# Performance work log

Hardware: AMD Instinct MI355X
Metric: run time of the kernel (lower is better)

## Reference

```python
import math
import jax, jax.numpy as jnp
from jax import lax

D_MODEL = 1024
BATCH = 32
SEQ = 256
DEPTH = 2
DEC_BATCH = 2
DEC_SEQ = 1024
PAST_LEN = 256

GRID_W = 64
MLA_HEADS = 4
MLA_NOPE = 64
MLA_ROPE = 32
MLA_V = 64
MLA_Q_LORA = 256
MLA_KV_LORA = 128
W_MLA = MLA_HEADS * MLA_V
W_CONV = 256
CONV_K = 3
DIFF_HEADS = 4
DIFF_QK = 64
DIFF_V = 2 * DIFF_QK
W_DIFF = DIFF_HEADS * DIFF_V
D_MIX = W_MLA + W_CONV + W_DIFF
IN_SIZES = (MLA_Q_LORA, MLA_KV_LORA, MLA_ROPE,
            W_CONV, W_CONV, W_CONV,
            DIFF_HEADS * 2 * DIFF_QK, DIFF_HEADS * 2 * DIFF_QK, W_DIFF,
            D_MIX)
D_IN = sum(IN_SIZES)
ROPE_THETA = 10000.0
Q_BLOCK = 128
EPS = 1e-6


def _split_offsets():
    acc, offs = 0, []
    for s in IN_SIZES[:-1]:
        acc += s
        offs.append(acc)
    return offs


def rmsnorm(x, g):
    xf = x.astype(jnp.float32)
    y = xf * lax.rsqrt(jnp.mean(xf * xf, axis=-1, keepdims=True) + EPS)
    return (y * g.astype(jnp.float32)).astype(x.dtype)


def grid_positions(n):
    rows = n // GRID_W
    row = jnp.broadcast_to(jnp.arange(rows)[:, None], (rows, GRID_W)).reshape(n)
    col = jnp.broadcast_to(jnp.arange(GRID_W)[None, :], (rows, GRID_W)).reshape(n)
    return row, col


def axial_tables(n, rot_dim):
    half = rot_dim // 2
    inv = ROPE_THETA ** (-(jnp.arange(0, half, 2, dtype=jnp.float32) / half))
    row, col = grid_positions(n)
    ang_r = row.astype(jnp.float32)[:, None] * inv
    ang_c = col.astype(jnp.float32)[:, None] * inv
    ang = jnp.concatenate([ang_r, ang_r, ang_c, ang_c], axis=-1)
    return jnp.cos(ang), jnp.sin(ang)


def _rot_half_axial(x):
    half = x.shape[-1] // 2
    q = half // 2
    xr, xc = x[..., :half], x[..., half:]
    rh = lambda t: jnp.concatenate([-t[..., q:], t[..., :q]], axis=-1)
    return jnp.concatenate([rh(xr), rh(xc)], axis=-1)


def apply_rope(x, cos, sin):
    xf = x.astype(jnp.float32)
    return (xf * cos + _rot_half_axial(xf) * sin).astype(x.dtype)


def map_query_blocks(f, q):
    b, n = q.shape[:2]
    nb = n // Q_BLOCK
    qb = q.reshape((b, nb, Q_BLOCK) + q.shape[2:]).swapaxes(0, 1)
    out = lax.map(f, qb)
    return out.swapaxes(0, 1).reshape((b, n) + out.shape[3:])


def mla_branch(c_q, c_kv, k_rope, q_norm, w_uq, kv_norm, w_ukv, rope, ctx):
    b, n = c_q.shape[:2]
    q = (rmsnorm(c_q, q_norm) @ w_uq).reshape(b, n, MLA_HEADS, MLA_NOPE + MLA_ROPE)
    ckv = rmsnorm(c_kv, kv_norm)
    if rope is not None:
        cos, sin = rope
        q = jnp.concatenate([q[..., :MLA_NOPE],
                             apply_rope(q[..., MLA_NOPE:], cos[:, None, :], sin[:, None, :])], axis=-1)
        k_rope_pos = apply_rope(k_rope, cos, sin)
    else:
        k_rope_pos = k_rope
    ckv_all, krope_all = ckv, k_rope_pos
    if ctx is not None:
        ckv_ctx, krope_ctx = ctx
        ckv_all = jnp.concatenate([ckv_ctx.astype(ckv.dtype), ckv], axis=1)
        krope_all = jnp.concatenate([krope_ctx.astype(k_rope_pos.dtype), k_rope_pos], axis=1)
    m = ckv_all.shape[1]
    kv = (ckv_all @ w_ukv).reshape(b, m, MLA_HEADS, MLA_NOPE + MLA_V)
    k_nope, v = kv[..., :MLA_NOPE], kv[..., MLA_NOPE:]
    scale = (MLA_NOPE + MLA_ROPE) ** -0.5
    k_nope_f = k_nope.astype(jnp.float32)
    krope_f = krope_all.astype(jnp.float32)

    def blk(qb):
        qf = qb.astype(jnp.float32)
        s = (jnp.einsum('bqhd,bkhd->bhqk', qf[..., :MLA_NOPE], k_nope_f)
             + jnp.einsum('bqhr,bkr->bhqk', qf[..., MLA_NOPE:], krope_f))
        p = jax.nn.softmax(s * scale, axis=-1)
        return jnp.einsum('bhqk,bkhd->bqhd', p.astype(v.dtype), v)

    o = map_query_blocks(blk, q).reshape(b, n, W_MLA)
    return o, ckv, k_rope


def conv_branch(bg, cg, xc, conv_w):
    u = cg * xc
    n = u.shape[1]
    pad = CONV_K // 2
    up = jnp.pad(u, ((0, 0), (pad, pad), (0, 0)))
    y = sum(up[:, j:j + n] * conv_w[j] for j in range(CONV_K))
    return bg * y


def diff_branch(q, k, v, lam, subln, lambda_init, rope, ctx):
    b, n = q.shape[:2]
    q = q.reshape(b, n, DIFF_HEADS, 2, DIFF_QK)
    k = k.reshape(b, n, DIFF_HEADS, 2, DIFF_QK)
    v = v.reshape(b, n, DIFF_HEADS, DIFF_V)
    k_ctx_out = k
    if rope is not None:
        cos, sin = rope
        cq, sq = cos[:, None, None, :], sin[:, None, None, :]
        q = apply_rope(q, cq, sq)
        k = apply_rope(k, cq, sq)
    k_all, v_all = k, v
    if ctx is not None:
        k_ctx, v_ctx = ctx
        k_all = jnp.concatenate([k_ctx.astype(k.dtype), k], axis=1)
        v_all = jnp.concatenate([v_ctx.astype(v.dtype), v], axis=1)
    lf = lam.astype(jnp.float32)
    lam_full = jnp.exp(jnp.sum(lf[0] * lf[1])) - jnp.exp(jnp.sum(lf[2] * lf[3])) + lambda_init
    k_f = k_all.astype(jnp.float32)
    scale = DIFF_QK ** -0.5

    def blk(qb):
        s = jnp.einsum('bqhad,bkhad->bhaqk', qb.astype(jnp.float32), k_f) * scale
        p = jax.nn.softmax(s, axis=-1)
        a = p[:, :, 0] - lam_full * p[:, :, 1]
        return jnp.einsum('bhqk,bkhe->bqhe', a.astype(v_all.dtype), v_all)

    o = map_query_blocks(blk, q)
    o = rmsnorm(o, subln) * (1.0 - lambda_init)
    return o.reshape(b, n, W_DIFF), k_ctx_out, v


def trunk_layer(x, cond, layer_idx, p, rope_mla, rope_diff, ctx):
    mod = jax.nn.silu(cond) @ p['ada_w'] + p['ada_b']
    shift, scale, gate = jnp.split(mod, 3, axis=-1)
    h = rmsnorm(x, p['norm_g']) * (1.0 + scale) + shift
    parts = jnp.split(h @ p['w_in'], _split_offsets(), axis=-1)
    c_q, c_kv, k_rope, cb, cc, cx, dq, dk, dv, z = parts
    if ctx is None:
        ctx_mla, ctx_diff = None, None
    else:
        ctx_mla, ctx_diff = (ctx[0], ctx[1]), (ctx[2], ctx[3])
    o_mla, ckv, kr = mla_branch(c_q, c_kv, k_rope, p['q_norm'], p['w_uq'], p['kv_norm'], p['w_ukv'],
                                rope_mla, ctx_mla)
    o_conv = conv_branch(cb, cc, cx, p['conv_w'])
    lambda_init = 0.8 - 0.6 * math.exp(-0.3 * layer_idx)
    o_diff, k_d, v_d = diff_branch(dq, dk, dv, p['lam'], p['subln'], lambda_init, rope_diff, ctx_diff)
    mix = jnp.concatenate([o_mla, o_conv, o_diff], axis=-1) * jax.nn.silu(z)
    x = x + gate * (mix @ p['w_out'])
    return x, (ckv, kr, k_d, v_d)


def setup_inputs(seed: int = 0) -> dict:
    key = jax.random.key(seed)
    ks = jax.random.split(key, 24)
    f32 = jnp.float32
    nrm = lambda k, shape, s: jax.random.normal(k, shape, f32) * s
    gain = lambda k, shape: 1.0 + 0.1 * jax.random.normal(k, shape, f32)
    return {
        "x_prompt": nrm(ks[0], (BATCH, SEQ, D_MODEL), 1.0),
        "x_sample": nrm(ks[1], (DEC_BATCH, DEC_SEQ, D_MODEL), 1.0),
        "c": nrm(ks[2], (DEC_BATCH, D_MODEL), 1.0),
        "cache_mla_ckv": nrm(ks[3], (DEC_BATCH, DEPTH, PAST_LEN, MLA_KV_LORA), 1.0),
        "cache_mla_krope": nrm(ks[4], (DEC_BATCH, DEPTH, PAST_LEN, MLA_ROPE), 1.0),
        "cache_diff_k": nrm(ks[5], (DEC_BATCH, DEPTH, PAST_LEN, DIFF_HEADS, 2, DIFF_QK), 1.0),
        "cache_diff_v": nrm(ks[6], (DEC_BATCH, DEPTH, PAST_LEN, DIFF_HEADS, DIFF_V), 1.0),
        "c_ctx": nrm(ks[7], (D_MODEL,), 1.0),
        "norm_g": gain(ks[8], (DEPTH, D_MODEL)),
        "ada_w": nrm(ks[9], (DEPTH, D_MODEL, 3 * D_MODEL), D_MODEL ** -0.5),
        "ada_b": nrm(ks[10], (DEPTH, 3 * D_MODEL), 0.02),
        "w_in": nrm(ks[11], (DEPTH, D_MODEL, D_IN), D_MODEL ** -0.5),
        "mla_q_norm": gain(ks[12], (DEPTH, MLA_Q_LORA)),
        "w_uq": nrm(ks[13], (DEPTH, MLA_Q_LORA, MLA_HEADS * (MLA_NOPE + MLA_ROPE)), MLA_Q_LORA ** -0.5),
        "mla_kv_norm": gain(ks[14], (DEPTH, MLA_KV_LORA)),
        "w_ukv": nrm(ks[15], (DEPTH, MLA_KV_LORA, MLA_HEADS * (MLA_NOPE + MLA_V)), MLA_KV_LORA ** -0.5),
        "conv_w": nrm(ks[16], (DEPTH, CONV_K, W_CONV), CONV_K ** -0.5),
        "diff_lambda": nrm(ks[17], (DEPTH, 4, DIFF_QK), 0.1),
        "diff_subln": gain(ks[18], (DEPTH, DIFF_V)),
        "w_out": nrm(ks[19], (DEPTH, D_MIX, D_MODEL), D_MIX ** -0.5),
        "final_norm": gain(ks[20], (D_MODEL,)),
    }


def reference(x_prompt, x_sample, c, cache_mla_ckv, cache_mla_krope, cache_diff_k, cache_diff_v,
              c_ctx, norm_g, ada_w, ada_b, w_in, mla_q_norm, w_uq, mla_kv_norm, w_ukv,
              conv_w, diff_lambda, diff_subln, w_out, final_norm):
    n_lat = x_sample.shape[1]
    rope_mla = axial_tables(n_lat, MLA_ROPE)
    rope_diff = axial_tables(n_lat, DIFF_QK)
    cond_ctx = c_ctx[None, None, :]
    cond_lat = c[:, None, :]
    h_ctx, h_lat = x_prompt, x_sample
    ckvs, krs, dks, dvs = [], [], [], []
    for l in range(DEPTH):
        p = dict(norm_g=norm_g[l], ada_w=ada_w[l], ada_b=ada_b[l], w_in=w_in[l],
                 q_norm=mla_q_norm[l], w_uq=w_uq[l], kv_norm=mla_kv_norm[l], w_ukv=w_ukv[l],
                 conv_w=conv_w[l], lam=diff_lambda[l], subln=diff_subln[l], w_out=w_out[l])
        h_ctx, (ckv, kr, dk, dv) = trunk_layer(h_ctx, cond_ctx, l, p, None, None, None)
        ckvs.append(ckv)
        krs.append(kr)
        dks.append(dk)
        dvs.append(dv)
        ctx = (cache_mla_ckv[:, l], cache_mla_krope[:, l], cache_diff_k[:, l], cache_diff_v[:, l])
        h_lat, _ = trunk_layer(h_lat, cond_lat, l, p, rope_mla, rope_diff, ctx)
    y_prompt = rmsnorm(h_ctx, final_norm)
    y_sample = rmsnorm(h_lat, final_norm)
    return (y_prompt, y_sample, jnp.stack(ckvs, axis=1), jnp.stack(krs, axis=1),
            jnp.stack(dks, axis=1), jnp.stack(dvs, axis=1))
```

## Files before the change

kernel.hip:

```cpp
#include <hip/hip_runtime.h>
#include <hip/hip_cooperative_groups.h>
#include <cstdio>
namespace cg = cooperative_groups;

typedef unsigned short bf16_t;
typedef short bf16x8 __attribute__((ext_vector_type(8)));
typedef float f32x2 __attribute__((ext_vector_type(2)));
typedef float f32x4 __attribute__((ext_vector_type(4)));
typedef float f32x16 __attribute__((ext_vector_type(16)));
typedef unsigned u32x2 __attribute__((ext_vector_type(2)));
typedef unsigned u32x4 __attribute__((ext_vector_type(4)));
typedef __bf16 bf16x2_t __attribute__((ext_vector_type(2)));

#ifndef REP
#define REP -1
#endif
#define DI __device__ __forceinline__
#define MFMA16(a, b, c) __builtin_amdgcn_mfma_f32_16x16x32_bf16((a), (b), (c), 0, 0, 0)
#define MFMA32(a, b, c) __builtin_amdgcn_mfma_f32_32x32x16_bf16((a), (b), (c), 0, 0, 0)

#define XCD_BAR_WORDS 3456
constexpr int NCTX = 8192, NTOK = 10240, NP = 3840;
constexpr float EPS = 1e-6f;
constexpr float QSCALE_M = 0.14724444602590306f;
constexpr float QSCALE_D = 0.18033688011112042f;
constexpr size_t OUT_CKV = 10485760, OUT_KR = 12582912, OUT_DK = 13107200, OUT_DV = 21495808;

__constant__ float INV16[16] = {1.000000000e+00f, 5.623413324e-01f, 3.162277639e-01f, 1.778279394e-01f, 1.000000015e-01f, 5.623413250e-02f, 3.162277490e-02f, 1.778279431e-02f,
                                9.999999776e-03f, 5.623413250e-03f, 3.162277630e-03f, 1.778279431e-03f, 1.000000047e-03f, 5.623413017e-04f, 3.162277571e-04f, 1.778279402e-04f};
__constant__ float INV8[8] = {1.000000000e+00f, 3.162277639e-01f, 1.000000015e-01f, 3.162277490e-02f, 9.999999776e-03f, 3.162277630e-03f, 1.000000047e-03f, 3.162277571e-04f};

constexpr size_t al256(size_t x) { return (x + 255) & ~(size_t)255; }
constexpr size_t OFF_bar = 0;
constexpr size_t OFF_WinT = OFF_bar + al256(XCD_BAR_WORDS * 4);
constexpr size_t OFF_WoutT = OFF_WinT + al256((size_t)2 * NP * 1024 * 2);
constexpr size_t OFF_WuqT = OFF_WoutT + al256((size_t)2 * 1024 * 1024 * 2);
constexpr size_t OFF_WukvTf = OFF_WuqT + al256((size_t)2 * 384 * 256 * 2);
constexpr size_t OFF_WukvT = OFF_WukvTf + al256((size_t)2 * 512 * 128 * 2);
constexpr size_t OFF_mod = OFF_WukvT + al256((size_t)2 * 512 * 128 * 2);
constexpr size_t OFF_ssq_q = OFF_mod + al256((size_t)2 * 3 * 3072 * 4);
constexpr size_t OFF_ssq_kv = OFF_ssq_q + al256((size_t)2 * NTOK * 4);
constexpr size_t OFF_ssq_x = OFF_ssq_kv + al256((size_t)2 * NTOK * 4);
constexpr size_t OFF_bw = OFF_ssq_x + al256((size_t)3 * NTOK * 4);
constexpr size_t OFF_ropeD = OFF_bw + al256((size_t)2 * 3 * NP * 4);
constexpr size_t OFF_ropeM = OFF_ropeD + al256(2048 * 4);
constexpr size_t OFF_wq = OFF_ropeM + al256(1024 * 4);
constexpr size_t OFF_hbuf = OFF_wq + al256(256);
constexpr size_t OFF_cq = OFF_hbuf + al256((size_t)NTOK * 1024 * 2);
constexpr size_t OFF_ckvraw = OFF_cq + al256((size_t)NTOK * 256 * 2);
constexpr size_t OFF_cckv = OFF_ckvraw + al256((size_t)NTOK * 128 * 2);
constexpr size_t OFF_convb = OFF_cckv + al256((size_t)2 * 512 * 128 * 2);
constexpr size_t OFF_dq = OFF_convb + al256((size_t)NTOK * 768 * 2);
constexpr size_t OFF_zs = OFF_dq + al256((size_t)NTOK * 512 * 2);
constexpr size_t OFF_qm = OFF_zs + al256((size_t)NTOK * 1024 * 2);
constexpr size_t OFF_KmC = OFF_qm + al256((size_t)NTOK * 384 * 2);
constexpr size_t OFF_KmL = OFF_KmC + al256((size_t)32 * 4 * 256 * 96 * 2);
constexpr size_t OFF_VmC = OFF_KmL + al256((size_t)2 * 983040 * 2);
constexpr size_t OFF_VmL = OFF_VmC + al256((size_t)32 * 4 * 64 * 256 * 2);
constexpr size_t OFF_KdC = OFF_VmL + al256((size_t)2 * 655360 * 2);
constexpr size_t OFF_KdL = OFF_KdC + al256((size_t)32 * 4 * 2 * 256 * 64 * 2);
constexpr size_t OFF_VdC = OFF_KdL + al256((size_t)2 * 1310720 * 2);
constexpr size_t OFF_VdL = OFF_VdC + al256((size_t)32 * 4 * 128 * 256 * 2);
constexpr size_t OFF_mix = OFF_VdL + al256((size_t)2 * 1310720 * 2);
constexpr size_t OFF_xbuf = OFF_mix + al256((size_t)NTOK * 1024 * 2);
constexpr size_t WS_TOTAL = OFF_xbuf + al256((size_t)NTOK * 1024 * 4);

struct Params {
  const float *x_prompt, *x_sample, *c, *cache_ckv, *cache_krope, *cache_dk, *cache_dv, *c_ctx;
  const float *norm_g, *ada_w, *ada_b, *w_in, *q_norm, *w_uq, *kv_norm, *w_ukv, *conv_w, *lam, *subln, *w_out, *final_norm;
  float* out;
  char* ws;
  DI unsigned* bar() const { return (unsigned*)(ws + OFF_bar); }
  DI bf16_t* WinT() const { return (bf16_t*)(ws + OFF_WinT); }
  DI bf16_t* WoutT() const { return (bf16_t*)(ws + OFF_WoutT); }
  DI bf16_t* WuqT() const { return (bf16_t*)(ws + OFF_WuqT); }
  DI bf16_t* WukvTf() const { return (bf16_t*)(ws + OFF_WukvTf); }
  DI bf16_t* WukvT() const { return (bf16_t*)(ws + OFF_WukvT); }
  DI float* mod() const { return (float*)(ws + OFF_mod); }
  DI float* ssq_q() const { return (float*)(ws + OFF_ssq_q); }
  DI float* ssq_kv() const { return (float*)(ws + OFF_ssq_kv); }
  DI float* ssq_x() const { return (float*)(ws + OFF_ssq_x); }
  DI float* bw() const { return (float*)(ws + OFF_bw); }
  DI float* ropeD() const { return (float*)(ws + OFF_ropeD); }
  DI float* ropeM() const { return (float*)(ws + OFF_ropeM); }
  DI int* wq() const { return (int*)(ws + OFF_wq); }
  DI bf16_t* hbuf() const { return (bf16_t*)(ws + OFF_hbuf); }
  DI bf16_t* cq() const { return (bf16_t*)(ws + OFF_cq); }
  DI bf16_t* ckvraw() const { return (bf16_t*)(ws + OFF_ckvraw); }
  DI bf16_t* cckv() const { return (bf16_t*)(ws + OFF_cckv); }
  DI bf16_t* convb() const { return (bf16_t*)(ws + OFF_convb); }
  DI bf16_t* dq() const { return (bf16_t*)(ws + OFF_dq); }
  DI bf16_t* zs() const { return (bf16_t*)(ws + OFF_zs); }
  DI bf16_t* qm() const { return (bf16_t*)(ws + OFF_qm); }
  DI bf16_t* KmC() const { return (bf16_t*)(ws + OFF_KmC); }
  DI bf16_t* KmL() const { return (bf16_t*)(ws + OFF_KmL); }
  DI bf16_t* VmC() const { return (bf16_t*)(ws + OFF_VmC); }
  DI bf16_t* VmL() const { return (bf16_t*)(ws + OFF_VmL); }
  DI bf16_t* KdC() const { return (bf16_t*)(ws + OFF_KdC); }
  DI bf16_t* KdL() const { return (bf16_t*)(ws + OFF_KdL); }
  DI bf16_t* VdC() const { return (bf16_t*)(ws + OFF_VdC); }
  DI bf16_t* VdL() const { return (bf16_t*)(ws + OFF_VdL); }
  DI bf16_t* mix() const { return (bf16_t*)(ws + OFF_mix); }
  DI float* xbuf() const { return (float*)(ws + OFF_xbuf); }
};

DI unsigned pk2(float a, float b) {
  f32x2 v = {a, b};
  bf16x2_t r = __builtin_convertvector(v, bf16x2_t);
  return __builtin_bit_cast(unsigned, r);
}
DI float bflo(unsigned u) { return __uint_as_float(u << 16); }
DI float bfhi(unsigned u) { return __uint_as_float(u & 0xffff0000u); }
DI bf16_t f2bf(float a) { return (bf16_t)(pk2(a, 0.f) & 0xffffu); }
DI float shx(float v, int o, int lane) { return __int_as_float(__builtin_amdgcn_ds_bpermute((lane ^ o) << 2, __float_as_int(v))); }
DI float wave_sum(float v, int lane) {
#pragma unroll
  for (int o = 32; o >= 1; o >>= 1) v += shx(v, o, lane);
  return v;
}
DI int opaque_tid() { int t = threadIdx.x; asm volatile("" : "+v"(t)); return t; }
DI int opaque_bid() { int b = blockIdx.x; asm volatile("" : "+s"(b)); return b; }
DI int rope_perm(int P) { return (P & 7) | ((P & 8) << 1) | ((P & 16) >> 1); }


#define XB_TMO      128
#define XB_XCNT(j)  (256  + 64 * (j))
#define XB_XSUB(j)  (1280 + 64 * (j))
#define XB_XGEN(j)  (2304 + 64 * (j))
#define XB_TOP      3328
#define XB_TOPGEN   3392
#define XB_SPIN_CAP (1u << 18)
DI unsigned xb_ld(unsigned* p)              { return __hip_atomic_load(p, __ATOMIC_RELAXED, __HIP_MEMORY_SCOPE_AGENT); }
DI unsigned xb_add(unsigned* p, unsigned v) { return __hip_atomic_fetch_add(p, v, __ATOMIC_RELAXED, __HIP_MEMORY_SCOPE_AGENT); }
DI unsigned xb_xcc_id() { return (unsigned)__builtin_amdgcn_s_getreg((3 << 11) | 20) & 0xFu; }
#define XB_SPIN(cond, bar) do { unsigned _sp = 0; while (cond) { __builtin_amdgcn_s_sleep(1); \
    if ((++_sp & 255u) == 0u) { if (xb_ld(&(bar)[XB_TMO])) break; if (_sp > XB_SPIN_CAP) { atomicAdd(&(bar)[XB_TMO], 1u); break; } } } } while (0)
#define LAS __attribute__((address_space(3)))
struct XcdBarrier { unsigned* bar; unsigned x; volatile LAS unsigned* st; };
DI XcdBarrier xcd_barrier_post(unsigned* bar, volatile LAS unsigned* st) {
  XcdBarrier b; b.bar = bar; b.x = xb_xcc_id(); b.st = st;
  if (threadIdx.x == 0) (void)xb_add(&bar[XB_XCNT(b.x)], 1u);
  return b;
}
DI void xcd_barrier_complete(unsigned* bar, unsigned x, unsigned& nloc, unsigned& nx) {
  const unsigned G = gridDim.x * gridDim.y * gridDim.z;
  unsigned sum, cnt, mine, sp = 0u;
  for (;;) {
    sum = 0u; cnt = 0u; mine = 0u;
#pragma unroll
    for (unsigned j = 0; j < 16; ++j) { const unsigned c = xb_ld(&bar[XB_XCNT(j)]); sum += c; cnt += (c > 0u) ? 1u : 0u; mine = (j == x) ? c : mine; }
    if (sum == G) break;
    __builtin_amdgcn_s_sleep(1);
    if ((++sp & 255u) == 0u) { if (xb_ld(&bar[XB_TMO])) break; if (sp > XB_SPIN_CAP) { atomicAdd(&bar[XB_TMO], 1u); break; } }
  }
  nloc = mine > 0u ? mine : 1u; nx = cnt > 0u ? cnt : 1u;
}
DI void xcd_barrier(const XcdBarrier& b) {
  asm volatile("s_waitcnt vmcnt(0)" ::: "memory");
  __syncthreads();
  if (threadIdx.x == 0) {
    unsigned* bar = b.bar;
    __builtin_amdgcn_s_waitcnt(0);
    unsigned nloc = b.st[0], nx = b.st[1];
    if (nloc == 0u) { xcd_barrier_complete(bar, b.x, nloc, nx); b.st[0] = nloc; b.st[1] = nx; }
    const unsigned old = xb_add(&bar[XB_XSUB(b.x)], 1u);
    const unsigned gen = old / nloc;
    if (old + 1u == (gen + 1u) * nloc) {
      __builtin_amdgcn_fence(__ATOMIC_RELEASE, "agent");
      asm volatile("s_waitcnt vmcnt(0)" ::: "memory");
      const unsigned og = xb_add(&bar[XB_TOP], 1u);
      const unsigned tg = og / nx;
      if (og + 1u == (tg + 1u) * nx) xb_add(&bar[XB_TOPGEN], 1u);
      else XB_SPIN(xb_ld(&bar[XB_TOPGEN]) == tg, bar);
      __builtin_amdgcn_fence(__ATOMIC_ACQUIRE, "agent");
      xb_add(&bar[XB_XGEN(b.x)], 1u);
      asm volatile("s_waitcnt vmcnt(0)" ::: "memory");
    } else {
      XB_SPIN(xb_ld(&bar[XB_XGEN(b.x)]) == gen, bar);
      __builtin_amdgcn_fence(__ATOMIC_ACQUIRE, "agent");
      asm volatile("s_waitcnt vmcnt(0)" ::: "memory");
    }
  }
  __syncthreads();
}

struct ColMapIn { DI int operator()(int n) const { if (n < 384) return n; if (n < 3712) return n + 32; if (n < 3744) return 384 + rope_perm(n - 3712); return -1; } };
struct ColMapId { DI int operator()(int n) const { return n; } };
struct ColMapUq { DI int operator()(int n) const { int h = n / 96, c = n - h * 96; if (c >= 64) c = 64 + rope_perm(c - 64); return h * 96 + c; } };

template <class CM>
DI void tconv_tile(const float* __restrict__ src, int ldsrc, bf16_t* __restrict__ dst, int K, int n0, int k0, const float* __restrict__ kscale, CM cm, float* sm, int tid) {
  const int tq = tid & 15, ty = tid >> 4;
  const int sc = cm(n0 + tq * 4);
  f32x4 v[4];
#pragma unroll
  for (int i = 0; i < 4; ++i) {
    const int kk = ty + i * 16;
    v[i] = (f32x4){0.f, 0.f, 0.f, 0.f};
    if (sc >= 0) v[i] = *(const f32x4*)(src + (size_t)(k0 + kk) * ldsrc + sc);
  }
#pragma unroll
  for (int i = 0; i < 4; ++i) {
    const int kk = ty + i * 16;
    const float s = kscale ? kscale[k0 + kk] : 1.f;
#pragma unroll
    for (int j = 0; j < 4; ++j) sm[kk * 65 + tq * 4 + j] = v[i][j] * s;
  }
  __syncthreads();
  const int kc = tid & 7, nn = tid >> 3;
#pragma unroll
  for (int ps = 0; ps < 2; ++ps) {
    const int n = nn + ps * 32;
    u32x4 o;
#pragma unroll
    for (int i = 0; i < 4; ++i) o[i] = pk2(sm[(kc * 8 + 2 * i) * 65 + n], sm[(kc * 8 + 2 * i + 1) * 65 + n]);
    *(u32x4*)(dst + (size_t)(n0 + n) * K + k0 + kc * 8) = o;
  }
  __syncthreads();
}

DI float silu_f(float x) { return x / (1.f + __expf(-x)); }

DI void mod_item(const Params& p, int it, float* sm, int tid) {
  const int l = it / 96, cb = it % 96;
  const int cqd = tid & 7, rg = tid >> 3;
  const float* W = p.ada_w + (size_t)l * 1024 * 3072 + cb * 32 + cqd * 4;
  float a0[4] = {0, 0, 0, 0}, a1[4] = {0, 0, 0, 0}, a2[4] = {0, 0, 0, 0};
#pragma unroll 16
  for (int i = 0; i < 32; ++i) {
    const int k = rg + i * 32;
    const f32x4 w = *(const f32x4*)(W + (size_t)k * 3072);
    const float s0 = silu_f(p.c_ctx[k]), s1 = silu_f(p.c[k]), s2 = silu_f(p.c[1024 + k]);
#pragma unroll
    for (int j = 0; j < 4; ++j) { a0[j] += s0 * w[j]; a1[j] += s1 * w[j]; a2[j] += s2 * w[j]; }
  }
#pragma unroll
  for (int j = 0; j < 4; ++j) {
    sm[(rg * 3 + 0) * 32 + cqd * 4 + j] = a0[j];
    sm[(rg * 3 + 1) * 32 + cqd * 4 + j] = a1[j];
    sm[(rg * 3 + 2) * 32 + cqd * 4 + j] = a2[j];
  }
  __syncthreads();
  if (tid < 96) {
    const int ci = tid >> 5, cc = tid & 31;
    float s = 0.f;
    for (int r = 0; r < 32; ++r) s += sm[(r * 3 + ci) * 32 + cc];
    const int col = cb * 32 + cc;
    p.mod()[(l * 3 + ci) * 3072 + col] = s + p.ada_b[l * 3072 + col];
  }
  __syncthreads();
}

DI void sincos_d(float ang, float& c, float& s) {
  const double TWO_PI = 6.283185307179586476925286766559;
  double x = (double)ang;
  x = x - TWO_PI * rint(x / TWO_PI);
  const double x2 = x * x;
  double ts = 1.0, tc = 1.0;
#pragma unroll
  for (int k = 12; k >= 1; --k) {
    ts = 1.0 - ts * x2 / (double)((2 * k) * (2 * k + 1));
    tc = 1.0 - tc * x2 / (double)((2 * k - 1) * (2 * k));
  }
  s = (float)(x * ts);
  c = (float)tc;
}

DI void phase0(const Params& p, char* smem) {
  float* sm = (float*)smem;
  const int tid = opaque_tid(), bid = opaque_bid();
  for (int it = bid; it < 2736; it += gridDim.x) {
    if (it < 1920) {
      const int l = it / 960, r = it % 960, kt = r / 60, nt = r % 60;
      tconv_tile(p.w_in + (size_t)l * 1024 * 3744, 3744, p.WinT() + (size_t)l * NP * 1024, 1024, nt * 64, kt * 64, nullptr, ColMapIn(), sm, tid);
    } else if (it < 2432) {
      const int j = it - 1920, l = j / 256, r = j % 256, kt = r / 16, nt = r % 16;
      tconv_tile(p.w_out + (size_t)l * 1024 * 1024, 1024, p.WoutT() + (size_t)l * 1024 * 1024, 1024, nt * 64, kt * 64, nullptr, ColMapId(), sm, tid);
    } else if (it < 2480) {
      const int j = it - 2432, l = j / 24, r = j % 24, kt = r / 6, nt = r % 6;
      tconv_tile(p.w_uq + (size_t)l * 256 * 384, 384, p.WuqT() + (size_t)l * 384 * 256, 256, nt * 64, kt * 64, p.q_norm + l * 256, ColMapUq(), sm, tid);
    } else if (it < 2512) {
      const int j = it - 2480, l = j / 16, r = j % 16, kt = r / 8, nt = r % 8;
      tconv_tile(p.w_ukv + (size_t)l * 128 * 512, 512, p.WukvTf() + (size_t)l * 512 * 128, 128, nt * 64, kt * 64, p.kv_norm + l * 128, ColMapId(), sm, tid);
    } else if (it < 2544) {
      const int j = it - 2512, l = j / 16, r = j % 16, kt = r / 8, nt = r % 8;
      tconv_tile(p.w_ukv + (size_t)l * 128 * 512, 512, p.WukvT() + (size_t)l * 512 * 128, 128, nt * 64, kt * 64, nullptr, ColMapId(), sm, tid);
    } else {
      mod_item(p, it - 2544, sm, tid);
    }
  }
  const int gstride = gridDim.x * 256, g0 = bid * 256 + tid;
  for (int i0 = g0; i0 < 524288; i0 += 4 * gstride) {
    float v[4];
#pragma unroll
    for (int u = 0; u < 4; ++u) {
      const int i = i0 + u * gstride;
      if (i < 524288) { const int cc = i & 511, t = (i >> 9) & 255, b = (i >> 17) & 1, l = i >> 18; v[u] = p.cache_dk[(size_t)((b * 2 + l) * 256 + t) * 512 + cc]; }
    }
#pragma unroll
    for (int u = 0; u < 4; ++u) {
      const int i = i0 + u * gstride;
      if (i < 524288) {
        const int cc = i & 511, t = (i >> 9) & 255, b = (i >> 17) & 1, l = i >> 18, h = cc >> 7, a = (cc >> 6) & 1, d = cc & 63;
        p.KdL()[(size_t)l * 1310720 + (size_t)(((b * 4 + h) * 2 + a) * 1280 + t) * 64 + d] = f2bf(v[u]);
      }
    }
  }
  for (int i0 = g0; i0 < 524288; i0 += 4 * gstride) {
    float v[4];
#pragma unroll
    for (int u = 0; u < 4; ++u) {
      const int j = i0 + u * gstride;
      if (j < 524288) { const int t = j & 255, e = (j >> 8) & 127, h = (j >> 15) & 3, b = (j >> 17) & 1, l = j >> 18; v[u] = p.cache_dv[(size_t)((b * 2 + l) * 256 + t) * 512 + h * 128 + e]; }
    }
#pragma unroll
    for (int u = 0; u < 4; ++u) {
      const int j = i0 + u * gstride;
      if (j < 524288) { const int t = j & 255, e = (j >> 8) & 127, h = (j >> 15) & 3, b = (j >> 17) & 1, l = j >> 18; p.VdL()[(size_t)l * 1310720 + (size_t)((b * 4 + h) * 128 + e) * 1280 + t] = f2bf(v[u]); }
    }
  }
  const int E2 = 131072, E3 = E2 + 131072, E4 = E3 + 1536, E5 = E4 + 40960 + 30720;
  for (int i = g0; i < E5; i += gstride) {
    if (i < E2) {
      const int j = i;
      const int r = j & 31, h = (j >> 5) & 3, t = (j >> 7) & 255, b = (j >> 15) & 1, l = j >> 16;
      p.KmL()[(size_t)l * 983040 + (size_t)((b * 4 + h) * 1280 + t) * 96 + 64 + r] = f2bf(p.cache_krope[(size_t)((b * 2 + l) * 256 + t) * 32 + r]);
    } else if (i < E3) {
      const int j = i - E2;
      const int cc = j & 127, t = (j >> 7) & 255, b = (j >> 15) & 1, l = j >> 16;
      p.cckv()[(size_t)l * 65536 + (b * 256 + t) * 128 + cc] = f2bf(p.cache_ckv[(size_t)((b * 2 + l) * 256 + t) * 128 + cc]);
    } else if (i < E4) {
      const int j = i - E3;
      float cs, sn;
      if (j < 1024) {
        const int pos = j >> 4, f = j & 15;
        sincos_d((float)pos * INV16[f], cs, sn);
        p.ropeD()[j] = cs; p.ropeD()[1024 + j] = sn;
      } else {
        const int jj = j - 1024, pos = jj >> 3, f = jj & 7;
        sincos_d((float)pos * INV8[f], cs, sn);
        p.ropeM()[jj] = cs; p.ropeM()[512 + jj] = sn;
      }
    } else {
      const int j = i - E4;
      if (j < 20480) p.ssq_q()[j] = 0.f; else if (j < 40960) p.ssq_kv()[j - 20480] = 0.f; else p.ssq_x()[j - 40960] = 0.f;
      if (j < 64) p.wq()[j] = 0;
    }
  }
}

DI void phase_norm(const Params& p, int l) {
  const int tid = opaque_tid(), bid = opaque_bid();
  const int lane = tid & 63;
  const int gw = bid * 4 + (tid >> 6), nw = gridDim.x * 4;
  if (l == 0) {
    for (int it = gw; it < 2 * NP; it += nw) {
      const int ll = it / NP, n = it % NP;
      const bf16_t* wrow = p.WinT() + ((size_t)ll * NP + n) * 1024 + lane * 16;
      const u32x4 w0 = *(const u32x4*)wrow, w1 = *(const u32x4*)(wrow + 8);
      float wv[16];
#pragma unroll
      for (int q = 0; q < 4; ++q) { wv[2 * q] = bflo(w0[q]); wv[2 * q + 1] = bfhi(w0[q]); wv[8 + 2 * q] = bflo(w1[q]); wv[8 + 2 * q + 1] = bfhi(w1[q]); }
#pragma unroll
      for (int ci = 0; ci < 3; ++ci) {
        const float* sh = p.mod() + (ll * 3 + ci) * 3072 + lane * 16;
        float s = 0.f;
#pragma unroll
        for (int q = 0; q < 4; ++q) { const f32x4 sv = *(const f32x4*)(sh + q * 4); s += sv[0] * wv[q * 4] + sv[1] * wv[q * 4 + 1] + sv[2] * wv[q * 4 + 2] + sv[3] * wv[q * 4 + 3]; }
        s = wave_sum(s, lane);
        if (lane == 0) p.bw()[(ll * 3 + ci) * NP + n] = s;
      }
    }
  }
  for (int row = gw; row < NTOK; row += nw) {
    const float* x = (l == 0) ? (row < NCTX ? p.x_prompt + (size_t)row * 1024 : p.x_sample + (size_t)(row - NCTX) * 1024) : p.xbuf() + (size_t)row * 1024;
    f32x4 v[4];
#pragma unroll
    for (int i = 0; i < 4; ++i) v[i] = *(const f32x4*)(x + i * 256 + lane * 4);
    if (l == 0) {
      float ss = 0.f;
#pragma unroll
      for (int i = 0; i < 4; ++i) ss += v[i][0] * v[i][0] + v[i][1] * v[i][1] + v[i][2] * v[i][2] + v[i][3] * v[i][3];
      ss = wave_sum(ss, lane);
      if (lane == 0) p.ssq_x()[row] = ss;
      const int ci = row < NCTX ? 0 : 1 + ((row - NCTX) >> 10);
      const float* md = p.mod() + ci * 3072;
#pragma unroll
      for (int i = 0; i < 4; ++i) {
        const int k = i * 256 + lane * 4;
        const f32x4 gg = *(const f32x4*)(p.norm_g + k), sc = *(const f32x4*)(md + 1024 + k);
        float o[4];
#pragma unroll
        for (int j = 0; j < 4; ++j) o[j] = v[i][j] * gg[j] * (1.f + sc[j]);
        u32x2 pk = {pk2(o[0], o[1]), pk2(o[2], o[3])};
        *(u32x2*)(p.hbuf() + (size_t)row * 1024 + k) = pk;
      }
    } else {
      const float rstd = rsqrtf(p.ssq_x()[2 * NTOK + row] * (1.f / 1024.f) + EPS);
#pragma unroll
      for (int i = 0; i < 4; ++i) {
        const int k = i * 256 + lane * 4;
        const f32x4 gg = *(const f32x4*)(p.final_norm + k);
        f32x4 o;
#pragma unroll
        for (int j = 0; j < 4; ++j) o[j] = v[i][j] * rstd * gg[j];
        *(f32x4*)(p.out + (size_t)row * 1024 + k) = o;
      }
    }
  }
}

template <int MB, int DEPTH, class Epi>
DI void gemm_tile(const bf16_t* __restrict__ A, int lda, const bf16_t* __restrict__ Bt, int ldb, int K, int row0, int col0, const Epi& epi, char* smem, int tid) {
  constexpr int ABYTES = MB * 32 * 128, STAGE = ABYTES + 16384;
  const int lane = tid & 63, w = tid >> 6, wr = w >> 1, wc = w & 1, fr = lane & 15, fq = lane >> 4;
  const int lrow = tid >> 3, lc8 = tid & 7, lch = lc8 >> 2, lrr = lrow & 15;
  const char* Ab = (const char*)(A + (size_t)row0 * lda);
  const char* Bb = (const char*)(Bt + (size_t)col0 * ldb);
  const unsigned voa = (unsigned)(lrow * lda + lc8 * 8) * 2u, vob = (unsigned)(lrow * ldb + lc8 * 8) * 2u;
  const int wbase = ((lrow >> 4) * 2 + lch) * 1024 + ((((lrr ^ lch) * 64) + (lc8 & 3) * 16) ^ ((lrr >> 3) << 5));
  const int rlo = (fr * 64 + fq * 16) ^ ((fr >> 3) << 5);
  u32x4 ra[DEPTH][MB], rb[DEPTH][4];
  f32x4 acc[MB][4];
#pragma unroll
  for (int m = 0; m < MB; ++m)
#pragma unroll
    for (int n = 0; n < 4; ++n) acc[m][n] = (f32x4){0.f, 0.f, 0.f, 0.f};
  const int nk = K >> 6;
#define GLOAD(S, K0)                                                                               \
  {                                                                                                \
    _Pragma("unroll") for (int ps = 0; ps < MB; ++ps) ra[S][ps] = *(const u32x4*)(Ab + ((size_t)ps * 64 * lda + (K0) * 2) + voa); \
    _Pragma("unroll") for (int ps = 0; ps < 4; ++ps) rb[S][ps] = *(const u32x4*)(Bb + ((size_t)ps * 64 * ldb + (K0) * 2) + vob);  \
    __builtin_amdgcn_sched_barrier(0);                                                             \
  }
#define SSTORE(S, BUF)                                                                             \
  {                                                                                                \
    char* sw = smem + (BUF) * STAGE + wbase;                                                       \
    _Pragma("unroll") for (int ps = 0; ps < MB; ++ps) *(u32x4*)(sw + ps * 4096) = ra[S][ps];        \
    _Pragma("unroll") for (int ps = 0; ps < 4; ++ps) *(u32x4*)(sw + ABYTES + ps * 4096) = rb[S][ps]; \
  }
#define COMPUTE(BUF)                                                                               \
// ... 574 lines not shown
    asm volatile("" : "+v"(tid));
#if REP >= 40
    { const bool isdiff = it < 128 || (it >= 192 && it < 704), ismla = (it >= 128 && it < 192) || (it >= 704 && it < 960), islat = it < 192;
      if (mask == 1 && !isdiff) continue; if (mask == 2 && !ismla) continue; if (mask == 3 && !islat) continue; if (mask == 4 && !(isdiff && islat)) continue; }
#endif
    if (it < 128 || (it >= 192 && it < 704)) {
      int b, h, qt; size_t row0; const bf16_t *kp, *vp; int nk;
      if (it < 128) {
        const int x = it & 7; b = x >> 2; h = x & 3; qt = it >> 3; row0 = NCTX + b * 1024 + qt * 64; nk = 1280;
        kp = p.KdL() + (size_t)l * 1310720 + (size_t)((b * 4 + h) * 2) * 1280 * 64; vp = p.VdL() + (size_t)l * 1310720 + (size_t)((b * 4 + h) * 128) * 1280;
      } else {
        const int j = it - 192, combo = (j & 7) | ((j >> 5) << 3); b = combo >> 2; h = combo & 3; qt = (j >> 3) & 3; row0 = b * 256 + qt * 64; nk = 256;
        kp = p.KdC() + (size_t)((b * 4 + h) * 2) * 256 * 64; vp = p.VdC() + (size_t)((b * 4 + h) * 128) * 256;
      }
      attn_item<64, 128, true, false>(p.dq() + row0 * 512 + h * 128, 512, kp, vp, nk, p.mix() + row0 * 1024 + 512 + h * 128, p.zs() + row0 * 1024 + 512 + h * 128,
                                      lamf, p.subln + l * 128, osc, smem, tid, it < 128 ? 16 : 0, qt);
    } else if (it < 960) {
      int b, h, qt; size_t row0; const bf16_t *kp, *vp; int nk;
      if (it < 192) {
        const int j = it - 128, x = j & 7; b = x >> 2; h = x & 3; qt = j >> 3; row0 = NCTX + b * 1024 + qt * 128; nk = 1280;
        kp = p.KmL() + (size_t)l * 983040 + (size_t)(b * 4 + h) * 1280 * 96; vp = p.VmL() + (size_t)l * 655360 + (size_t)((b * 4 + h) * 64) * 1280;
      } else {
        const int j = it - 704, combo = (j & 7) | ((j >> 4) << 3); b = combo >> 2; h = combo & 3; qt = (j >> 3) & 1; row0 = b * 256 + qt * 128; nk = 256;
        kp = p.KmC() + (size_t)(b * 4 + h) * 256 * 96; vp = p.VmC() + (size_t)((b * 4 + h) * 64) * 256;
      }
      attn_item<96, 64, false, false>(p.qm() + row0 * 384 + h * 96, 384, kp, vp, nk, p.mix() + row0 * 1024 + h * 64, p.zs() + row0 * 1024 + h * 64, 0.f, nullptr, 1.f, smem, tid, it < 192 ? 8 : 0, qt);
    } else {
      conv_item(p, l, it - 960, tid);
    }
  }
}

DI void phase_inproj(const Params& p, int l, char* smem, bool atom = true, bool skip = false) {
  EpiIn epi{p, l, atom, skip};
  const int tid = opaque_tid(), bid = opaque_bid();
  const int xcd = bid & 7, nloc = (gridDim.x + 7 - xcd) >> 3;
  for (int j = bid >> 3; j < 300; j += nloc) {
    const int mt = xcd * 10 + j % 10, nt = j / 10;
    gemm_tile<4, 2>(p.hbuf(), 1024, p.WinT() + (size_t)l * NP * 1024, 1024, 1024, mt * 128, nt * 128, epi, smem, tid);
  }
}

DI void phase_upproj(const Params& p, int l, char* smem, bool fix = true) {
  const int tid = opaque_tid(), bid = opaque_bid();
  if (fix) {
    const float* g = p.kv_norm + l * 128;
    for (int i = bid * 256 + tid; i < NCTX * 32; i += gridDim.x * 256) {
      const int row = i >> 5, c = (i & 31) * 4, b = row >> 8, t = row & 255;
      const float f = rsqrtf(p.ssq_kv()[l * NTOK + row] * (1.f / 128.f) + EPS);
      float* d = p.out + OUT_CKV + (size_t)((b * 2 + l) * 256 + t) * 128 + c;
      f32x4 v = *(f32x4*)d;
      const f32x4 gg = *(const f32x4*)(g + c);
#pragma unroll
      for (int j = 0; j < 4; ++j) v[j] *= f * gg[j];
      *(f32x4*)d = v;
    }
  }
  EpiQ eq{p, l};
  EpiKV ek0{p, l, 0}, ek1{p, l, 1};
  for (int it = bid; it < 464; it += gridDim.x) {
    if (it < 192) {
      const int mt = it / 3, nt = it % 3;
      gemm_tile<5, 1>(p.cq(), 256, p.WuqT() + (size_t)l * 384 * 256, 256, 256, mt * 160, nt * 128, eq, smem, tid);
    } else if (it < 448) {
      const int j = it - 192, mt = j >> 2, nt = j & 3;
      gemm_tile<5, 1>(p.ckvraw(), 128, p.WukvTf() + (size_t)l * 512 * 128, 128, 128, mt * 160, nt * 128, ek0, smem, tid);
    } else {
      const int j = it - 448, mt = j >> 2, nt = j & 3;
      gemm_tile<4, 1>(p.cckv() + (size_t)l * 65536, 128, p.WukvT() + (size_t)l * 512 * 128, 128, 128, mt * 128, nt * 128, ek1, smem, tid);
    }
  }
}

DI void phase_outproj(const Params& p, int l, char* smem) {
  EpiOut epi{p, l};
  const int tid = opaque_tid(), bid = opaque_bid();
  for (int it = bid; it < 512; it += gridDim.x) {
    const int mt = it >> 3, nt = it & 7;
    gemm_tile<5, 1>(p.mix(), 1024, p.WoutT() + (size_t)l * 1024 * 1024, 1024, 1024, mt * 160, nt * 128, epi, smem, tid);
  }
}

__global__ void __launch_bounds__(256, 2) fwd_megakernel(Params p) {
  __shared__ __attribute__((aligned(16))) char smem[73728];
  __shared__ __attribute__((aligned(16))) unsigned xb_words[4];
  cg::grid_group grid = cg::this_grid();
  if (p.ws == nullptr) grid.sync();
  if (threadIdx.x == 0) { xb_words[0] = 0u; xb_words[1] = 0u; xb_words[2] = 0u; xb_words[3] = 0u; }
  __syncthreads();
  const XcdBarrier xb = xcd_barrier_post(p.bar(), (volatile LAS unsigned*)xb_words);
#define GSYNC() xcd_barrier(xb)
  phase0(p, smem);
#if REP == 0
  GSYNC(); phase0(p, smem);
#endif
#pragma unroll
  for (int l = 0; l < 2; ++l) {
    GSYNC();
    if (l == 0) { phase_norm(p, 0); GSYNC(); }
#if REP == 2
    phase_inproj(p, l, smem, false); GSYNC();
#endif
#if REP == 7
    phase_inproj(p, l, smem, false, p.ws != nullptr); GSYNC();
#endif
    phase_inproj(p, l, smem);
    GSYNC();
#if REP == 3
    phase_upproj(p, l, smem, false); GSYNC();
#endif
    phase_upproj(p, l, smem);
    GSYNC();
#if REP == 4
    phase_mix(p, l, smem); GSYNC();
#endif
#if REP >= 40
    phase_mix(p, l, smem, REP - 40); GSYNC();
#endif
    phase_mix(p, l, smem);
    GSYNC();
#if REP == 5
    if (l == 0) { phase_outproj(p, l, smem); GSYNC(); }
#endif
    phase_outproj(p, l, smem);
  }
  GSYNC();
  phase_norm(p, 2);
#if REP == 6
  for (int i = 0; i < 10; ++i) GSYNC();
#endif
}

extern "C" void kernel_launch(void* const* d_in, const int* in_sizes, int n_in, void* d_out, int out_size, void* d_ws, size_t ws_size, hipStream_t stream) {
  static int grid_blocks = 0;
  if (!grid_blocks) {
    int dev = 0, cus = 0, per_cu = 0;
    hipGetDevice(&dev);
    hipDeviceGetAttribute(&cus, hipDeviceAttributeMultiprocessorCount, dev);
    hipOccupancyMaxActiveBlocksPerMultiprocessor(&per_cu, fwd_megakernel, 256, 0);
    if (per_cu > 2) per_cu = 2;
    if (per_cu < 1) per_cu = 1;
    grid_blocks = cus * per_cu;
  }
  Params p{};
  p.x_prompt = (const float*)d_in[0]; p.x_sample = (const float*)d_in[1]; p.c = (const float*)d_in[2];
  p.cache_ckv = (const float*)d_in[3]; p.cache_krope = (const float*)d_in[4]; p.cache_dk = (const float*)d_in[5]; p.cache_dv = (const float*)d_in[6];
  p.c_ctx = (const float*)d_in[7]; p.norm_g = (const float*)d_in[8]; p.ada_w = (const float*)d_in[9]; p.ada_b = (const float*)d_in[10];
  p.w_in = (const float*)d_in[11]; p.q_norm = (const float*)d_in[12]; p.w_uq = (const float*)d_in[13]; p.kv_norm = (const float*)d_in[14];
  p.w_ukv = (const float*)d_in[15]; p.conv_w = (const float*)d_in[16]; p.lam = (const float*)d_in[17]; p.subln = (const float*)d_in[18];
  p.w_out = (const float*)d_in[19]; p.final_norm = (const float*)d_in[20];
  p.out = (float*)d_out;
  p.ws = (char*)d_ws;
  if (ws_size < WS_TOTAL) fprintf(stderr, "workspace too small\n");
  hipMemsetAsync(d_ws, 0, XCD_BAR_WORDS * 4, stream);
  void* args[] = {&p};
  hipError_t e = hipLaunchCooperativeKernel((void*)fwd_megakernel, dim3(grid_blocks), dim3(256), args, 0, stream);
  if (e != hipSuccess) fprintf(stderr, "cooperative launch failed: %s (grid %d)\n", hipGetErrorString(e), grid_blocks);
}
```

Measured before the change: 665.6 us.

## Split adaLN modulation over K with atomics and double-buffer weight transposes

The adaLN modulation GEMV is now split across K chunks into 384 items. Each item loads 16 weight rows up front, and the partial sums are combined with atomicAdd into a mod buffer. That buffer is moved next to the barrier words so the existing memset can zero it. The weight transpose/convert tiles in phase 0 are software-pipelined: the next tile's global loads are issued before the current tile is staged through shared memory and written. The aim is to shorten the phase-0 setup by raising parallelism and hiding load latency. The cost is extra registers, float atomics with nondeterministic summation order, and a larger memset.

```diff
diff --git a/kernel.hip b/kernel.hip
--- a/kernel.hip
+++ b/kernel.hip
@@ -32,13 +32,13 @@
 
 constexpr size_t al256(size_t x) { return (x + 255) & ~(size_t)255; }
 constexpr size_t OFF_bar = 0;
-constexpr size_t OFF_WinT = OFF_bar + al256(XCD_BAR_WORDS * 4);
+constexpr size_t OFF_mod = OFF_bar + al256(XCD_BAR_WORDS * 4);
+constexpr size_t OFF_WinT = OFF_mod + al256((size_t)2 * 3 * 3072 * 4);
 constexpr size_t OFF_WoutT = OFF_WinT + al256((size_t)2 * NP * 1024 * 2);
 constexpr size_t OFF_WuqT = OFF_WoutT + al256((size_t)2 * 1024 * 1024 * 2);
 constexpr size_t OFF_WukvTf = OFF_WuqT + al256((size_t)2 * 384 * 256 * 2);
 constexpr size_t OFF_WukvT = OFF_WukvTf + al256((size_t)2 * 512 * 128 * 2);
-constexpr size_t OFF_mod = OFF_WukvT + al256((size_t)2 * 512 * 128 * 2);
-constexpr size_t OFF_ssq_q = OFF_mod + al256((size_t)2 * 3 * 3072 * 4);
+constexpr size_t OFF_ssq_q = OFF_WukvT + al256((size_t)2 * 512 * 128 * 2);
 constexpr size_t OFF_ssq_kv = OFF_ssq_q + al256((size_t)2 * NTOK * 4);
 constexpr size_t OFF_ssq_x = OFF_ssq_kv + al256((size_t)2 * NTOK * 4);
 constexpr size_t OFF_bw = OFF_ssq_x + al256((size_t)3 * NTOK * 4);
@@ -222,31 +222,34 @@
 DI float silu_f(float x) { return x / (1.f + __expf(-x)); }
 
 DI void mod_item(const Params& p, int it, float* sm, int tid) {
-  const int l = it / 96, cb = it % 96;
-  const int cqd = tid & 7, rg = tid >> 3;
-  const float* W = p.ada_w + (size_t)l * 1024 * 3072 + cb * 32 + cqd * 4;
+  const int l = it / 192, r = it % 192, cg = r >> 4, kc = r & 15;
+  const int c4 = tid & 63, rg = tid >> 6;
+  const int k0 = kc * 64 + rg * 16;
+  const float* W = p.ada_w + (size_t)l * 1024 * 3072 + (size_t)k0 * 3072 + cg * 256 + c4 * 4;
+  f32x4 w[16];
+#pragma unroll
+  for (int i = 0; i < 16; ++i) w[i] = *(const f32x4*)(W + (size_t)i * 3072);
   float a0[4] = {0, 0, 0, 0}, a1[4] = {0, 0, 0, 0}, a2[4] = {0, 0, 0, 0};
-#pragma unroll 16
-  for (int i = 0; i < 32; ++i) {
-    const int k = rg + i * 32;
-    const f32x4 w = *(const f32x4*)(W + (size_t)k * 3072);
+#pragma unroll
+  for (int i = 0; i < 16; ++i) {
+    const int k = k0 + i;
     const float s0 = silu_f(p.c_ctx[k]), s1 = silu_f(p.c[k]), s2 = silu_f(p.c[1024 + k]);
 #pragma unroll
-    for (int j = 0; j < 4; ++j) { a0[j] += s0 * w[j]; a1[j] += s1 * w[j]; a2[j] += s2 * w[j]; }
+    for (int j = 0; j < 4; ++j) { a0[j] += s0 * w[i][j]; a1[j] += s1 * w[i][j]; a2[j] += s2 * w[i][j]; }
   }
 #pragma unroll
   for (int j = 0; j < 4; ++j) {
-    sm[(rg * 3 + 0) * 32 + cqd * 4 + j] = a0[j];
-    sm[(rg * 3 + 1) * 32 + cqd * 4 + j] = a1[j];
-    sm[(rg * 3 + 2) * 32 + cqd * 4 + j] = a2[j];
+    sm[(rg * 3 + 0) * 256 + c4 * 4 + j] = a0[j];
+    sm[(rg * 3 + 1) * 256 + c4 * 4 + j] = a1[j];
+    sm[(rg * 3 + 2) * 256 + c4 * 4 + j] = a2[j];
   }
   __syncthreads();
-  if (tid < 96) {
-    const int ci = tid >> 5, cc = tid & 31;
-    float s = 0.f;
-    for (int r = 0; r < 32; ++r) s += sm[(r * 3 + ci) * 32 + cc];
-    const int col = cb * 32 + cc;
-    p.mod()[(l * 3 + ci) * 3072 + col] = s + p.ada_b[l * 3072 + col];
+#pragma unroll
+  for (int ci = 0; ci < 3; ++ci) {
+    float s = sm[(0 * 3 + ci) * 256 + tid] + sm[(1 * 3 + ci) * 256 + tid] + sm[(2 * 3 + ci) * 256 + tid] + sm[(3 * 3 + ci) * 256 + tid];
+    const int col = cg * 256 + tid;
+    if (kc == 0) s += p.ada_b[l * 3072 + col];
+    atomicAdd(p.mod() + (l * 3 + ci) * 3072 + col, s);
   }
   __syncthreads();
 }
@@ -266,27 +269,81 @@
   c = (float)tc;
 }
 
+struct TcDesc { const float* src; bf16_t* dst; const float* kscale; int ld, K, n0, k0, sc; };
+DI void tc_decode(const Params& p, int it, int tid, TcDesc& d) {
+  const int tq = tid & 15;
+  if (it < 1920) {
+    const int l = it / 960, r = it % 960;
+    d.src = p.w_in + (size_t)l * 1024 * 3744; d.ld = 3744; d.dst = p.WinT() + (size_t)l * NP * 1024; d.K = 1024; d.n0 = (r % 60) * 64; d.k0 = (r / 60) * 64; d.kscale = nullptr;
+    d.sc = ColMapIn()(d.n0 + tq * 4);
+  } else if (it < 2432) {
+    const int j = it - 1920, l = j / 256, r = j % 256;
+    d.src = p.w_out + (size_t)l * 1024 * 1024; d.ld = 1024; d.dst = p.WoutT() + (size_t)l * 1024 * 1024; d.K = 1024; d.n0 = (r % 16) * 64; d.k0 = (r / 16) * 64; d.kscale = nullptr;
+    d.sc = d.n0 + tq * 4;
+  } else if (it < 2480) {
+    const int j = it - 2432, l = j / 24, r = j % 24;
+    d.src = p.w_uq + (size_t)l * 256 * 384; d.ld = 384; d.dst = p.WuqT() + (size_t)l * 384 * 256; d.K = 256; d.n0 = (r % 6) * 64; d.k0 = (r / 6) * 64; d.kscale = p.q_norm + l * 256;
+    d.sc = ColMapUq()(d.n0 + tq * 4);
+  } else {
+    const int j = (it - 2480) & 31, l = j / 16, r = j % 16;
+    const bool folded = it < 2512;
+    d.src = p.w_ukv + (size_t)l * 128 * 512; d.ld = 512; d.dst = (folded ? p.WukvTf() : p.WukvT()) + (size_t)l * 512 * 128; d.K = 128; d.n0 = (r % 8) * 64; d.k0 = (r / 8) * 64;
+    d.kscale = folded ? p.kv_norm + l * 128 : nullptr;
+    d.sc = d.n0 + tq * 4;
+  }
+}
+DI void tc_load(const TcDesc& d, int tid, f32x4 (&v)[4]) {
+  const int ty = tid >> 4;
+#pragma unroll
+  for (int i = 0; i < 4; ++i) {
+    v[i] = (f32x4){0.f, 0.f, 0.f, 0.f};
+    if (d.sc >= 0) v[i] = *(const f32x4*)(d.src + (size_t)(d.k0 + ty + i * 16) * d.ld + d.sc);
+  }
+  __builtin_amdgcn_sched_barrier(0);
+}
+DI void tc_finish(const TcDesc& d, int tid, f32x4 (&v)[4], float* sm) {
+  const int tq = tid & 15, ty = tid >> 4;
+#pragma unroll
+  for (int i = 0; i < 4; ++i) {
+    const int kk = ty + i * 16;
+    const float s = d.kscale ? d.kscale[d.k0 + kk] : 1.f;
+#pragma unroll
+    for (int j = 0; j < 4; ++j) sm[kk * 65 + tq * 4 + j] = v[i][j] * s;
+  }
+  __syncthreads();
+  const int kc = tid & 7, nn = tid >> 3;
+#pragma unroll
+  for (int ps = 0; ps < 2; ++ps) {
+    const int n = nn + ps * 32;
+    u32x4 o;
+#pragma unroll
+    for (int i = 0; i < 4; ++i) o[i] = pk2(sm[(kc * 8 + 2 * i) * 65 + n], sm[(kc * 8 + 2 * i + 1) * 65 + n]);
+    *(u32x4*)(d.dst + (size_t)(d.n0 + n) * d.K + d.k0 + kc * 8) = o;
+  }
+  __syncthreads();
+}
+
 DI void phase0(const Params& p, char* smem) {
   float* sm = (float*)smem;
   const int tid = opaque_tid(), bid = opaque_bid();
-  for (int it = bid; it < 2736; it += gridDim.x) {
-    if (it < 1920) {
-      const int l = it / 960, r = it % 960, kt = r / 60, nt = r % 60;
-      tconv_tile(p.w_in + (size_t)l * 1024 * 3744, 3744, p.WinT() + (size_t)l * NP * 1024, 1024, nt * 64, kt * 64, nullptr, ColMapIn(), sm, tid);
-    } else if (it < 2432) {
-      const int j = it - 1920, l = j / 256, r = j % 256, kt = r / 16, nt = r % 16;
-      tconv_tile(p.w_out + (size_t)l * 1024 * 1024, 1024, p.WoutT() + (size_t)l * 1024 * 1024, 1024, nt * 64, kt * 64, nullptr, ColMapId(), sm, tid);
-    } else if (it < 2480) {
-      const int j = it - 2432, l = j / 24, r = j % 24, kt = r / 6, nt = r % 6;
-      tconv_tile(p.w_uq + (size_t)l * 256 * 384, 384, p.WuqT() + (size_t)l * 384 * 256, 256, nt * 64, kt * 64, p.q_norm + l * 256, ColMapUq(), sm, tid);
-    } else if (it < 2512) {
-      const int j = it - 2480, l = j / 16, r = j % 16, kt = r / 8, nt = r % 8;
-      tconv_tile(p.w_ukv + (size_t)l * 128 * 512, 512, p.WukvTf() + (size_t)l * 512 * 128, 128, nt * 64, kt * 64, p.kv_norm + l * 128, ColMapId(), sm, tid);
-    } else if (it < 2544) {
-      const int j = it - 2512, l = j / 16, r = j % 16, kt = r / 8, nt = r % 8;
-      tconv_tile(p.w_ukv + (size_t)l * 128 * 512, 512, p.WukvT() + (size_t)l * 512 * 128, 128, nt * 64, kt * 64, nullptr, ColMapId(), sm, tid);
-    } else {
-      mod_item(p, it - 2544, sm, tid);
+  const int G = gridDim.x;
+  for (int it = bid; it < 384; it += G) mod_item(p, it, sm, tid);
+  {
+    TcDesc da, db;
+    f32x4 va[4], vb[4];
+    int it = bid;
+    bool ha = it < 2544;
+    if (ha) { tc_decode(p, it, tid, da); tc_load(da, tid, va); }
+    while (ha) {
+      const int itb = it + G;
+      const bool hb = itb < 2544;
+      if (hb) { tc_decode(p, itb, tid, db); tc_load(db, tid, vb); }
+      tc_finish(da, tid, va, sm);
+      if (!hb) break;
+      it = itb + G;
+      ha = it < 2544;
+      if (ha) { tc_decode(p, it, tid, da); tc_load(da, tid, va); }
+      tc_finish(db, tid, vb, sm);
     }
   }
   const int gstride = gridDim.x * 256, g0 = bid * 256 + tid;
@@ -1167,7 +1224,7 @@
   p.out = (float*)d_out;
   p.ws = (char*)d_ws;
   if (ws_size < WS_TOTAL) fprintf(stderr, "workspace too small\n");
-  hipMemsetAsync(d_ws, 0, XCD_BAR_WORDS * 4, stream);
+  hipMemsetAsync(d_ws, 0, OFF_WinT, stream);
   void* args[] = {&p};
   hipError_t e = hipLaunchCooperativeKernel((void*)fwd_megakernel, dim3(grid_blocks), dim3(256), args, 0, stream);
   if (e != hipSuccess) fprintf(stderr, "cooperative launch failed: %s (grid %d)\n", hipGetErrorString(e), grid_blocks);
```

After: 638.1 us. -4.1%, faster.
